# Performance work log

Hardware: AMD Instinct MI355X
Metric: run time of the kernel (lower is better)

## Reference

```python
"""Two layers of a hybrid decoder trunk with four parallel token mixers merged by
Griffin-style per-channel sigmoid gates, each layer followed by a SwiGLU FFN.

Per layer (pre-RMSNorm residual block):
  h  = RMSNorm(x)
  z  = h @ W_in   (single combined projection, columns partitioned among all
                   head groups of all mixers plus the four branch gates)
  A: DSA-style sparse attention (lightning indexer -> top-k key gather, QK-norm, NoPE)
  B: multi-scale causal pooling mixer (PoolFormer style, windows 2/4/8/16)
  C: chunked causal spatial-gating MLP (gMLP style, chunks of 128)
  D: stick-breaking attention (strictly causal, log-space cumulative sums)
  each branch -> D_MODEL via its own projection, merged as sum_n sigmoid(g_n) * y_n,
  then one output projection; x = x + merged
  x = x + SwiGLU(RMSNorm(x))

Input x: (BATCH, SEQ, D_MODEL) float32.  Output: (BATCH, SEQ, D_MODEL).
"""
import jax, jax.numpy as jnp
from jax import lax
import numpy as np

D_MODEL = 1024
BATCH = 4
SEQ = 4096
DEPTH = 2

N_BRANCH = 4
MIX_WIDTH = D_MODEL // N_BRANCH
EPS = 1e-6
Q_BLOCK = 128

A_HEAD_DIM = 64
A_HEADS = MIX_WIDTH // A_HEAD_DIM
IDX_HEADS = 8
IDX_DIM = 32
TOPK_MAX = 256

POOL_WINDOWS = (2, 4, 8, 16)
POOL_GROUPS = len(POOL_WINDOWS)
POOL_GROUP_DIM = MIX_WIDTH // POOL_GROUPS

GMLP_CHUNK = 128
GMLP_GROUPS = 4
GMLP_GROUP_DIM = MIX_WIDTH // GMLP_GROUPS

SB_HEAD_DIM = 64
SB_HEADS = MIX_WIDTH // SB_HEAD_DIM

D_FF = ((8 * D_MODEL + 3 * 256 - 1) // (3 * 256)) * 256

SPLIT_SIZES = (
    MIX_WIDTH, MIX_WIDTH, MIX_WIDTH,
    IDX_HEADS * IDX_DIM,
    IDX_DIM,
    IDX_HEADS,
    MIX_WIDTH,
    MIX_WIDTH, MIX_WIDTH,
    MIX_WIDTH, MIX_WIDTH, MIX_WIDTH,
    N_BRANCH * D_MODEL,
)
D_IN = sum(SPLIT_SIZES)


def _split_points():
    return [int(c) for c in np.cumsum(np.array(SPLIT_SIZES))[:-1]]


def rms_norm(x, g):
    xf = x.astype(jnp.float32)
    y = xf * lax.rsqrt(jnp.mean(xf * xf, axis=-1, keepdims=True) + EPS)
    return (y * g.astype(jnp.float32)).astype(x.dtype)


def layer_norm(x, g):
    xf = x.astype(jnp.float32)
    mu = jnp.mean(xf, axis=-1, keepdims=True)
    xc = xf - mu
    y = xc * lax.rsqrt(jnp.mean(xc * xc, axis=-1, keepdims=True) + EPS)
    return (y * g.astype(jnp.float32)).astype(x.dtype)


def sparse_indexed_attention(q, k, v, q_idx, k_idx, w_idx, q_norm, k_norm):
    """q,k,v: (B,S,H,Dh); q_idx: (B,S,HI,DI); k_idx: (B,S,DI); w_idx: (B,S,HI).
    Indexer I[t,s] = sum_h w[t,h] relu(q_idx[t,h].k_idx[s]) over causal s<=t;
    each query keeps the top-k keys (k = min(256, L/4)) and attends over the gathered keys."""
    B, S, H, Dh = q.shape
    topk = min(TOPK_MAX, S // 4)
    q = rms_norm(q, q_norm)
    k = rms_norm(k, k_norm)
    scale = Dh ** -0.5
    n_blocks = S // Q_BLOCK
    s_pos = jnp.arange(S)
    k_idx_f = k_idx.astype(jnp.float32)

    def block(i):
        start = i * Q_BLOCK
        qb = lax.dynamic_slice_in_dim(q, start, Q_BLOCK, axis=1)
        qib = lax.dynamic_slice_in_dim(q_idx, start, Q_BLOCK, axis=1).astype(jnp.float32)
        wb = lax.dynamic_slice_in_dim(w_idx, start, Q_BLOCK, axis=1).astype(jnp.float32)
        t_pos = start + jnp.arange(Q_BLOCK)
        head_scores = jax.nn.relu(jnp.einsum('bthd,bsd->bths', qib, k_idx_f))
        idx_score = jnp.einsum('bth,bths->bts', wb, head_scores)
        causal = s_pos[None, :] <= t_pos[:, None]
        idx_score = jnp.where(causal[None], idx_score, -jnp.inf)
        _, sel = lax.top_k(idx_score, topk)
        valid = sel <= t_pos[None, :, None]
        k_sel = jax.vmap(lambda kk, ii: kk[ii])(k, sel)
        v_sel = jax.vmap(lambda vv, ii: vv[ii])(v, sel)
        logits = jnp.einsum('bthd,btkhd->bhtk', qb, k_sel).astype(jnp.float32) * scale
        logits = jnp.where(valid[:, None], logits, -jnp.inf)
        p = jax.nn.softmax(logits, axis=-1).astype(v.dtype)
        return jnp.einsum('bhtk,btkhd->bthd', p, v_sel)

    out = lax.map(block, jnp.arange(n_blocks))
    return out.transpose(1, 0, 2, 3, 4).reshape(B, S, H * Dh)


def multiscale_pool(p, w_grp, scale):
    """p: (B,S,MIX_WIDTH). Group g: causal trailing mean over POOL_WINDOWS[g]
    positions (clipped at the sequence start) minus the token, per-group linear map,
    per-channel scale."""
    B, S, _ = p.shape
    pg = p.reshape(B, S, POOL_GROUPS, POOL_GROUP_DIM).astype(jnp.float32)
    csum = jnp.pad(jnp.cumsum(pg, axis=1), ((0, 0), (1, 0), (0, 0), (0, 0)))
    pos = jnp.arange(S)
    means = []
    for g, w in enumerate(POOL_WINDOWS):
        lo_idx = jnp.maximum(pos + 1 - w, 0)
        cnt = jnp.minimum(pos + 1, w).astype(jnp.float32)
        means.append((csum[:, 1:, g] - csum[:, lo_idx, g]) / cnt[None, :, None])
    pooled = jnp.stack(means, axis=2) - pg
    y = jnp.einsum('bsgc,gcd->bsgd', pooled, w_grp.astype(jnp.float32))
    return (y.reshape(B, S, MIX_WIDTH) * scale.astype(jnp.float32)).astype(p.dtype)


def chunked_spatial_gating(u, v, ln_g, w_s, b_s):
    """u, v: (B,S,MIX_WIDTH). Within chunks of GMLP_CHUNK positions:
    u * (tril(W_s[g]) @ LN(v)_g + b_g) per head group g."""
    B, S, _ = v.shape
    v = layer_norm(v, ln_g)
    vg = v.reshape(B, S // GMLP_CHUNK, GMLP_CHUNK, GMLP_GROUPS, GMLP_GROUP_DIM)
    mask = jnp.tril(jnp.ones((GMLP_CHUNK, GMLP_CHUNK), dtype=w_s.dtype))
    mixed = jnp.einsum('gts,bnsgd->bntgd', w_s * mask[None], vg)
    mixed = mixed + b_s.T[None, None, :, :, None]
    return u * mixed.reshape(B, S, MIX_WIDTH)


def stick_breaking_attention(q, k, v):
    """q,k,v: (B,S,H,Dh). A[t,s] = beta_ts * prod_{s<j<t}(1 - beta_tj), s < t,
    beta = sigmoid(q.k / sqrt(Dh)), computed in log space with reverse cumulative sums."""
    B, S, H, Dh = q.shape
    scale = Dh ** -0.5
    n_blocks = S // Q_BLOCK
    s_pos = jnp.arange(S)

    def block(i):
        start = i * Q_BLOCK
        qb = lax.dynamic_slice_in_dim(q, start, Q_BLOCK, axis=1)
        t_pos = start + jnp.arange(Q_BLOCK)
        z = jnp.einsum('bthd,bshd->bhts', qb, k).astype(jnp.float32) * scale
        strict = (s_pos[None, :] < t_pos[:, None])[None, None]
        log_1m = jnp.where(strict, jax.nn.log_sigmoid(-z), 0.0)
        tail = lax.cumsum(log_1m, axis=3, reverse=True) - log_1m
        a = jnp.where(strict, jnp.exp(jax.nn.log_sigmoid(z) + tail), 0.0)
        return jnp.einsum('bhts,bshd->bthd', a.astype(v.dtype), v)

    out = lax.map(block, jnp.arange(n_blocks))
    return out.transpose(1, 0, 2, 3, 4).reshape(B, S, H * Dh)


def hybrid_mixer(h, w_in, q_norm, k_norm, pool_w, pool_scale,
                 gm_norm, gm_ws, gm_b, w_branch, w_out):
    B, S, _ = h.shape
    z = h @ w_in
    (aq, ak, av, iq, ik, iw, pin, gu, gv, sq, sk, sv, gl) = jnp.split(z, _split_points(), axis=-1)
    o_a = sparse_indexed_attention(
        aq.reshape(B, S, A_HEADS, A_HEAD_DIM), ak.reshape(B, S, A_HEADS, A_HEAD_DIM),
        av.reshape(B, S, A_HEADS, A_HEAD_DIM), iq.reshape(B, S, IDX_HEADS, IDX_DIM),
        ik, iw, q_norm, k_norm)
    o_b = multiscale_pool(pin, pool_w, pool_scale)
    o_c = chunked_spatial_gating(jax.nn.gelu(gu), jax.nn.gelu(gv), gm_norm, gm_ws, gm_b)
    o_d = stick_breaking_attention(
        sq.reshape(B, S, SB_HEADS, SB_HEAD_DIM), sk.reshape(B, S, SB_HEADS, SB_HEAD_DIM),
        sv.reshape(B, S, SB_HEADS, SB_HEAD_DIM))
    o = jnp.stack([o_a, o_b, o_c, o_d], axis=2)
    proj = jnp.einsum('bsnw,nwd->bsnd', o, w_branch)
    gate = jax.nn.sigmoid(gl.astype(jnp.float32)).reshape(B, S, N_BRANCH, D_MODEL)
    merged = jnp.sum(gate.astype(proj.dtype) * proj, axis=2)
    return merged @ w_out


def swiglu_ffn(h, w_gate, w_up, w_down):
    return (jax.nn.silu(h @ w_gate) * (h @ w_up)) @ w_down


def setup_inputs(seed: int = 0) -> dict:
    key = jax.random.key(seed)
    ks = jax.random.split(key, 17)
    f32 = jnp.float32

    def nrm(k, shape, s):
        return jax.random.normal(k, shape, f32) * s

    return {
        "x": nrm(ks[0], (BATCH, SEQ, D_MODEL), 1.0),
        "mix_norm": 1.0 + nrm(ks[1], (DEPTH, D_MODEL), 0.05),
        "w_in": nrm(ks[2], (DEPTH, D_MODEL, D_IN), D_MODEL ** -0.5),
        "attn_q_norm": 1.0 + nrm(ks[3], (DEPTH, A_HEAD_DIM), 0.05),
        "attn_k_norm": 1.0 + nrm(ks[4], (DEPTH, A_HEAD_DIM), 0.05),
        "pool_w": nrm(ks[5], (DEPTH, POOL_GROUPS, POOL_GROUP_DIM, POOL_GROUP_DIM), POOL_GROUP_DIM ** -0.5),
        "pool_scale": 1.0 + nrm(ks[6], (DEPTH, MIX_WIDTH), 0.05),
        "gmlp_norm": 1.0 + nrm(ks[7], (DEPTH, MIX_WIDTH), 0.05),
        "gmlp_w_s": nrm(ks[8], (DEPTH, GMLP_GROUPS, GMLP_CHUNK, GMLP_CHUNK), GMLP_CHUNK ** -0.5),
        "gmlp_b": 1.0 + nrm(ks[9], (DEPTH, GMLP_GROUPS, GMLP_CHUNK), 0.1),
        "w_branch": nrm(ks[10], (DEPTH, N_BRANCH, MIX_WIDTH, D_MODEL), MIX_WIDTH ** -0.5),
        "w_out": nrm(ks[11], (DEPTH, D_MODEL, D_MODEL), D_MODEL ** -0.5),
        "ffn_norm": 1.0 + nrm(ks[12], (DEPTH, D_MODEL), 0.05),
        "w_ffn_gate": nrm(ks[13], (DEPTH, D_MODEL, D_FF), D_MODEL ** -0.5),
        "w_ffn_up": nrm(ks[14], (DEPTH, D_MODEL, D_FF), D_MODEL ** -0.5),
        "w_ffn_down": nrm(ks[15], (DEPTH, D_FF, D_MODEL), D_FF ** -0.5),
    }


def reference(x, mix_norm, w_in, attn_q_norm, attn_k_norm, pool_w, pool_scale,
              gmlp_norm, gmlp_w_s, gmlp_b, w_branch, w_out, ffn_norm,
              w_ffn_gate, w_ffn_up, w_ffn_down):
    for l in range(DEPTH):
        h = rms_norm(x, mix_norm[l])
        x = x + hybrid_mixer(h, w_in[l], attn_q_norm[l], attn_k_norm[l], pool_w[l],
                             pool_scale[l], gmlp_norm[l], gmlp_w_s[l], gmlp_b[l],
                             w_branch[l], w_out[l])
        h = rms_norm(x, ffn_norm[l])
        x = x + swiglu_ffn(h, w_ffn_gate[l], w_ffn_up[l], w_ffn_down[l])
    return x
```

## Files before the change

### kernel.hip

```cpp
#include <hip/hip_runtime.h>
#include <hip/hip_cooperative_groups.h>
#include <cstdio>
#include <cstdint>
namespace pg8 {
#define PG8_LAS __attribute__((address_space(3)))
typedef unsigned short bf16_t;
typedef short bf16x8 __attribute__((ext_vector_type(8)));
typedef float f32x4 __attribute__((ext_vector_type(4)));
typedef unsigned u32x4 __attribute__((ext_vector_type(4)));
constexpr int BM = 256, BK = 64, HALF = 128, HTB = HALF * BK * 2  , STAGE_BYTES = 8 * HTB, NXCD = 8, WGM = 8;

__host__ __device__ __forceinline__ int lds_byte(int r, int c) { const int st = (r >> 4) * 2 + (c >> 5), rr = r & 15, cc = c & 31, ob = rr * 64 + cc * 2; return st * 1024 + (ob ^ (((ob >> 9) & 1) << 5)); }
__host__ __device__ __forceinline__ void stage_rc(int b, int& R, int& C) { const int st = b / 1024, sb = b % 1024, swz = sb ^ (((sb >> 9) & 1) << 5); R = (st >> 1) * 16 + swz / 64; C = (st & 1) * 32 + (swz % 64) / 2; }
__host__ __device__ __forceinline__ int perm32(int rho) { const int n = rho >> 4, i = rho & 15; return 8 * (i >> 2) + 4 * n + (i & 3); }

struct Unit { int pm, pn; };
struct Gemm { const bf16_t* A; const bf16_t* Bt; int M, N, K; };

struct StaticOrder {
    int nM, nN, nwg, G, c;
    __host__ __device__ void init(int M, int N, int G_, int c_) { nM = M / BM; nN = N / BM; nwg = nM * nN; G = G_; c = c_; }
    __host__ __device__ bool next(int i, Unit& u) const {
        const long L = (long)i * G + c; if (L >= nwg) return false;
        int wgid = (int)L; { const int q = nwg / NXCD, r = nwg % NXCD, xcd = wgid % NXCD, off = wgid / NXCD; wgid = (xcd < r ? xcd * (q + 1) : r * (q + 1) + (xcd - r) * q) + off; }
// ... 226 lines not shown
#pragma unroll
                for (int m = 0; m < 4; ++m) { const int row = row0 + ai * 128 + m * 16; const int b = row >> 12, t = row & 4095;
#pragma unroll
                    for (int bj = 0; bj < 2; ++bj)
#pragma unroll
                        for (int n = 0; n < 2; ++n) { const f32x4 v = (acc[ai][bj][m][n] * rr[ai][m]);
#pragma unroll
                            for (int i = 0; i < 4; ++i) T[((size_t)b * 256 + bj * 128 + cl + 4 * n + i) * 4096 + t] = f2bf(v[i]); }
                }
            return;
        }
        if (pn == 10) {
            if (wc == 0) {
#pragma unroll
                for (int ai = 0; ai < 2; ++ai)
#pragma unroll
                    for (int m = 0; m < 4; ++m) { const f32x4 v0 = (acc[ai][0][m][0] * rr[ai][m]), v1 = (acc[ai][0][m][1] * rr[ai][m]);
                        u32x4 w; w.x = cvt_pk_bf16(v0[0], v0[1]); w.y = cvt_pk_bf16(v0[2], v0[3]); w.z = cvt_pk_bf16(v1[0], v1[1]); w.w = cvt_pk_bf16(v1[2], v1[3]);
                        *(u32x4*)(IK + (size_t)(row0 + ai * 128 + m * 16) * 32 + 8 * fq) = w; }
            } else if (wc == 1 && fq == 0) {
#pragma unroll
                for (int ai = 0; ai < 2; ++ai)
#pragma unroll
                    for (int m = 0; m < 4; ++m) { float* p = IW + (size_t)(row0 + ai * 128 + m * 16) * 8; *(f32x4*)p = (acc[ai][0][m][0] * rr[ai][m]); *(f32x4*)(p + 4) = (acc[ai][0][m][1] * rr[ai][m]); }
            }
            return;
        }
        {
            bf16_t* T = pn == 3 ? IQ : pn == 4 ? PIN : pn == 5 ? GU : pn == 6 ? GV : pn == 7 ? SQ : SK;
            const bool act = (pn == 5 || pn == 6); const float sc = pn == 7 ? 0.125f : 1.f;
#pragma unroll
            for (int ai = 0; ai < 2; ++ai)
#pragma unroll
                for (int m = 0; m < 4; ++m) { bf16_t* rp = T + (size_t)(row0 + ai * 128 + m * 16) * 256 + cl;
#pragma unroll
                    for (int bj = 0; bj < 2; ++bj) { f32x4 v0 = (acc[ai][bj][m][0] * rr[ai][m]) * sc, v1 = (acc[ai][bj][m][1] * rr[ai][m]) * sc;
                        if (act) {
#pragma unroll
                            for (int i = 0; i < 4; ++i) { v0[i] = gelu_tanh(v0[i]); v1[i] = gelu_tanh(v1[i]); } }
                        u32x4 w; w.x = cvt_pk_bf16(v0[0], v0[1]); w.y = cvt_pk_bf16(v0[2], v0[3]); w.z = cvt_pk_bf16(v1[0], v1[1]); w.w = cvt_pk_bf16(v1[2], v1[3]);
                        *(u32x4*)(rp + bj * 128) = w; }
                }
        }
    }
};

struct EpiMerge {
    static constexpr bool PERM = true, AFTER_DRAIN = false, HOOK = true;
    const unsigned char* G; bf16_t* MG;
    __device__ __forceinline__ void hook(f32x4 (&acc)[2][2][4][2], const Unit& u, int s, int wr, int wc, int fr, int fq) const {
        const int row0 = u.pm * 256 + wr * 64 + fr; const int col0 = u.pn * 256 + wc * 32 + 8 * fq;
        const unsigned char* gp0 = G + (size_t)row0 * 4096 + s * 1024 + col0;
#pragma unroll
        for (int ai = 0; ai < 2; ++ai)
#pragma unroll
            for (int m = 0; m < 4; ++m) {
#pragma unroll
                for (int bj = 0; bj < 2; ++bj) { const unsigned char* gp = gp0 + (size_t)(ai * 128 + m * 16) * 4096 + bj * 128;
                    const u32x2 ga = *(const u32x2*)gp, gb = *(const u32x2*)(gp + 1024);
#pragma unroll
                    for (int i = 0; i < 4; ++i) {
                        const float a0 = fmaxf((float)((ga.x >> (8 * i)) & 255u), 1.f), b0 = fmaxf((float)((gb.x >> (8 * i)) & 255u), 1.f);
                        const float a1 = fmaxf((float)((ga.y >> (8 * i)) & 255u), 1.f), b1 = fmaxf((float)((gb.y >> (8 * i)) & 255u), 1.f);
                        acc[ai][bj][m][0][i] *= a0 * __builtin_amdgcn_rcpf(b0); acc[ai][bj][m][1][i] *= a1 * __builtin_amdgcn_rcpf(b1); }
                }
                asm volatile("" ::: "memory"); }
    }
    __device__ __forceinline__ void operator()(const f32x4 (&acc)[2][2][4][2], const Unit& u, int wr, int wc, int fr, int fq) const {
        const int row0 = u.pm * 256 + wr * 64 + fr; const int col0 = u.pn * 256 + wc * 32 + 8 * fq;
        const unsigned char* gp0 = G + (size_t)row0 * 4096 + 3 * 1024 + col0; bf16_t* mp0 = MG + (size_t)row0 * 1024 + col0;
#pragma unroll
        for (int ai = 0; ai < 2; ++ai)
#pragma unroll
            for (int m = 0; m < 4; ++m) {
#pragma unroll
                for (int bj = 0; bj < 2; ++bj) { const size_t ro = (size_t)(ai * 128 + m * 16);
                    const u32x2 gb = *(const u32x2*)(gp0 + ro * 4096 + bj * 128);
                    f32x4 v0 = acc[ai][bj][m][0], v1 = acc[ai][bj][m][1];
#pragma unroll
                    for (int i = 0; i < 4; ++i) { v0[i] *= fmaxf((float)((gb.x >> (8 * i)) & 255u), 1.f) * (1.f / 255.f); v1[i] *= fmaxf((float)((gb.y >> (8 * i)) & 255u), 1.f) * (1.f / 255.f); }
                    u32x4 w; w.x = cvt_pk_bf16(v0[0], v0[1]); w.y = cvt_pk_bf16(v0[2], v0[3]); w.z = cvt_pk_bf16(v1[0], v1[1]); w.w = cvt_pk_bf16(v1[2], v1[3]);
                    *(u32x4*)(mp0 + ro * 1024 + bj * 128) = w; }
                asm volatile("" ::: "memory"); }
    }
};

struct EpiResid {
    static constexpr bool PERM = true, AFTER_DRAIN = false, HOOK = false;
    const float* base; float* out; bf16_t* XB; float* SS; int stat;
    __device__ __forceinline__ void operator()(const f32x4 (&acc)[2][2][4][2], const Unit& u, int wr, int wc, int fr, int fq) const {
        const int row0 = u.pm * 256 + wr * 64 + fr; const int col0 = u.pn * 256 + wc * 32 + 8 * fq;
#pragma unroll
        for (int ai = 0; ai < 2; ++ai)
#pragma unroll
            for (int m = 0; m < 4; ++m) { const int row = row0 + ai * 128 + m * 16; const size_t off = (size_t)row * 1024 + col0; float ssum = 0.f;
#pragma unroll
                for (int bj = 0; bj < 2; ++bj) { const f32x4 b0 = *(const f32x4*)(base + off + bj * 128), b1 = *(const f32x4*)(base + off + bj * 128 + 4);
                    const f32x4 o0 = b0 + acc[ai][bj][m][0], o1 = b1 + acc[ai][bj][m][1];
                    *(f32x4*)(out + off + bj * 128) = o0; *(f32x4*)(out + off + bj * 128 + 4) = o1;
                    if (stat) { u32x4 w; w.x = cvt_pk_bf16(o0[0], o0[1]); w.y = cvt_pk_bf16(o0[2], o0[3]); w.z = cvt_pk_bf16(o1[0], o1[1]); w.w = cvt_pk_bf16(o1[2], o1[3]);
                        *(u32x4*)(XB + off + bj * 128) = w;
                        ssum += ((o0[0] * o0[0] + o0[1] * o0[1]) + (o0[2] * o0[2] + o0[3] * o0[3])) + ((o1[0] * o1[0] + o1[1] * o1[1]) + (o1[2] * o1[2] + o1[3] * o1[3])); } }
                if (stat) { ssum += __shfl_xor(ssum, 16); ssum += __shfl_xor(ssum, 32); if (fq == 0) atomicAdd(SS + row, ssum); }
                asm volatile("" ::: "memory"); }
    }
};

struct EpiSwiGLU {
    static constexpr bool PERM = true, AFTER_DRAIN = false, HOOK = false;
    bf16_t* ACT; const float* SS;
    __device__ __forceinline__ void operator()(const f32x4 (&acc)[2][2][4][2], const Unit& u, int wr, int wc, int fr, int fq) const {
        const int row0 = u.pm * 256 + wr * 64 + fr; const int f0 = u.pn * 128 + wc * 32 + 8 * fq;
#pragma unroll
        for (int ai = 0; ai < 2; ++ai)
#pragma unroll
            for (int m = 0; m < 4; ++m) { f32x4 r[2]; const float rs = __builtin_amdgcn_rsqf(SS[row0 + ai * 128 + m * 16] * (1.f / 1024.f) + EPSN);
#pragma unroll
                for (int n = 0; n < 2; ++n) { const f32x4 g = acc[ai][0][m][n] * rs, up = acc[ai][1][m][n] * rs;
#pragma unroll
                    for (int i = 0; i < 4; ++i) r[n][i] = g[i] * sigmoidf_(g[i]) * up[i]; }
                u32x4 w; w.x = cvt_pk_bf16(r[0][0], r[0][1]); w.y = cvt_pk_bf16(r[0][2], r[0][3]); w.z = cvt_pk_bf16(r[1][0], r[1][1]); w.w = cvt_pk_bf16(r[1][2], r[1][3]);
                *(u32x4*)(ACT + (size_t)(row0 + ai * 128 + m * 16) * DFF + f0) = w; }
    }
};

__device__ __forceinline__ void cvt_item(const float* src, int ld, int col0, int nvalid, int K, bf16_t* WT, int dst_row0, int kb, LAS float* scr, int lane, const float* rs = nullptr) {
    const int k0 = 64 * kb, c = lane & 31;
#pragma unroll 8
    for (int i = 0; i < 32; ++i) { const int kk = 2 * i + (lane >> 5); float v = 0.f; if (c < nvalid) v = src[(size_t)(k0 + kk) * ld + col0 + c]; if (rs) v *= rs[k0 + kk]; scr[kk * 33 + c] = v; }
    LDS_WAIT();
    const int c8 = lane & 7;
#pragma unroll
    for (int j = 0; j < 4; ++j) { const int n = (lane >> 3) + 8 * j; const LAS float* s = scr + (8 * c8) * 33 + n;
        u32x4 o; o.x = cvt_pk_bf16(s[0 * 33], s[1 * 33]); o.y = cvt_pk_bf16(s[2 * 33], s[3 * 33]); o.z = cvt_pk_bf16(s[4 * 33], s[5 * 33]); o.w = cvt_pk_bf16(s[6 * 33], s[7 * 33]);
        *(u32x4*)(WT + (size_t)(dst_row0 + n) * K + k0 + 8 * c8) = o; }
    LDS_WAIT();
}
__device__ __forceinline__ float wave_sum(float v) {
#pragma unroll
    for (int o = 1; o < 64; o <<= 1) v += __shfl_xor(v, o);
    return v;
}
__device__ __forceinline__ float wave_max(float v) {
#pragma unroll
    for (int o = 1; o < 64; o <<= 1) v = fmaxf(v, __shfl_xor(v, o));
    return v;
}
__device__ __forceinline__ void rmsnorm_rows(const float* xs, const float* gamma, bf16_t* XN, int gw, int ngw, int lane) {
    f32x4 gm[4];
#pragma unroll
    for (int j = 0; j < 4; ++j) gm[j] = *(const f32x4*)(gamma + 4 * lane + 256 * j);
    for (int m = gw; m < M_; m += ngw) {
        const f32x4* xr = (const f32x4*)(xs + (size_t)m * DM) + lane; f32x4 v[4]; float s = 0.f;
#pragma unroll
        for (int j = 0; j < 4; ++j) { v[j] = xr[64 * j]; s += (v[j].x * v[j].x + v[j].y * v[j].y) + (v[j].z * v[j].z + v[j].w * v[j].w); }
        const float r = __builtin_amdgcn_rsqf(wave_sum(s) * (1.f / DM) + EPSN);
        u32x2* o8 = (u32x2*)(XN + (size_t)m * DM) + lane;
#pragma unroll
        for (int j = 0; j < 4; ++j) { const f32x4 y = v[j] * r * gm[j]; o8[64 * j] = (u32x2){cvt_pk_bf16(y.x, y.y), cvt_pk_bf16(y.z, y.w)}; }
    }
}

__device__ __forceinline__ void x_to_bf16_ss(const float* xs, bf16_t* XN, float* SS, int gw, int ngw, int lane) {
    for (int m = gw; m < M_; m += ngw) {
        const f32x4* xr = (const f32x4*)(xs + (size_t)m * DM) + lane; f32x4 v[4]; float s = 0.f;
#pragma unroll
        for (int j = 0; j < 4; ++j) { v[j] = xr[64 * j]; s += (v[j].x * v[j].x + v[j].y * v[j].y) + (v[j].z * v[j].z + v[j].w * v[j].w); }
        s = wave_sum(s);
        u32x2* o8 = (u32x2*)(XN + (size_t)m * DM) + lane;
#pragma unroll
        for (int j = 0; j < 4; ++j) o8[64 * j] = (u32x2){cvt_pk_bf16(v[j].x, v[j].y), cvt_pk_bf16(v[j].z, v[j].w)};
        if (lane == 0) SS[m] = s;
    }
}
struct Ptrs {
    const float *mix_g, *ffn_g, *w_in, *qn, *kn, *pool_w, *pool_scale, *gm_norm, *gm_ws, *gm_b, *w_branch, *w_out, *w_gate, *w_up, *w_down;
};

__device__ __forceinline__ void convert_weights(const Ptrs& P, unsigned char* ws, LAS float* scr, int gw, int ngw, int lane, int gtid, int ngt) {
    bf16_t* WinT = (bf16_t*)(ws + WS_WIN); bf16_t* WbT = (bf16_t*)(ws + WS_WB); bf16_t* WoutT = (bf16_t*)(ws + WS_WOUT); bf16_t* WguT = (bf16_t*)(ws + WS_WGU);
    bf16_t* WdT = (bf16_t*)(ws + WS_WD); bf16_t* WpT = (bf16_t*)(ws + WS_WP); bf16_t* Wtril = (bf16_t*)(ws + WS_WS);
    constexpr int I_A = 216 * 16, I_B = 512, I_C = 512, I_D = 176 * 16, I_E = 32 * 44, I_F = 8, NIT = I_A + I_B + I_C + I_D + I_E + I_F;
    for (int it = gw; it < NIT; it += ngw) {
        int r = it;
        if (r < I_A) { const int rb = r >> 4, kb = r & 15, tile = rb >> 3, sub = rb & 7; int col0, nv = 32;
            if (tile <= 1) col0 = tile * 256 + (sub & 3) * 64 + (sub >> 2) * 32;
            else if (tile == 2) col0 = 512 + sub * 32;
            else if (tile == 3) col0 = 768 + sub * 32;
            else if (tile <= 9) col0 = 1064 + (tile - 4) * 256 + sub * 32;
            else if (tile == 10) { col0 = sub == 0 ? 1024 : 1056; nv = sub == 0 ? 32 : (sub == 1 ? 8 : 0); }
            else col0 = 2600 + (tile - 11) * 256 + sub * 32;
            cvt_item(P.w_in, DIN, col0, nv, 1024, WinT, rb * 32, kb, scr, lane, P.mix_g); continue; }
        r -= I_A;
        if (r < I_B) { const int rb = r >> 4, kb = r & 15; cvt_item(P.w_branch, 1024, rb * 32, 32, 1024, WbT, rb * 32, kb, scr, lane); continue; }
        r -= I_B;
        if (r < I_C) { const int rb = r >> 4, kb = r & 15; cvt_item(P.w_out, 1024, rb * 32, 32, 1024, WoutT, rb * 32, kb, scr, lane); continue; }
        r -= I_C;
        if (r < I_D) { const int rb = r >> 4, kb = r & 15, tile = rb >> 3, sub = rb & 7;
            cvt_item((sub >> 2) ? P.w_up : P.w_gate, DFF, tile * 128 + (sub & 3) * 32, 32, 1024, WguT, rb * 32, kb, scr, lane, P.ffn_g); continue; }
        r -= I_D;
        if (r < I_E) { const int rb = r / 44, kb = r % 44; cvt_item(P.w_down, 1024, rb * 32, 32, DFF, WdT, rb * 32, kb, scr, lane); continue; }
        r -= I_E;
        { const int gp = r >> 1, rb = r & 1; cvt_item(P.pool_w + gp * 4096, 64, rb * 32, 32, 64, WpT + gp * 4096, rb * 32, 0, scr, lane); }
    }
    for (int e = gtid; e < 4 * 128 * 128; e += ngt) { const int s = e & 127, t = (e >> 7) & 127; Wtril[e] = (s <= t) ? f2bf(P.gm_ws[e]) : (unsigned short)0; }
}

__device__ __forceinline__ unsigned mono_key(float s) { const unsigned b = __float_as_uint(s); return b ^ ((unsigned)((int)b >> 31) | 0x80000000u); }

#define wr_lane(dst, sval, ln) asm volatile("s_nop 4\n\tv_writelane_b32 %0, %1, %2\n\ts_nop 1" : "+v"(dst) : "s"(sval), "n"(ln))
template <int NBLK> __device__ __forceinline__ unsigned a1_bisect(const unsigned (&v)[64], int& cpre) {
    unsigned prefix = 0u; cpre = 0;
#pragma unroll 1
    for (int bit = 31; bit >= 0; --bit) {
        const unsigned cand = prefix | (1u << bit);
        int cnt = 0;
#pragma unroll
        for (int blk = 0; blk < NBLK; ++blk) {
            unsigned long long bl[8];
#pragma unroll
            for (int k = 0; k < 8; ++k) bl[k] = __ballot(v[blk * 8 + k] >= cand);
            __builtin_amdgcn_sched_barrier(0);
#pragma unroll
            for (int k = 0; k < 8; ++k) cnt += __builtin_popcountll(bl[k]);
            __builtin_amdgcn_sched_barrier(0);
        }
        if (cnt >= 256) { prefix = cand; cpre = cnt; if (cnt == 256) break; }
    }
    return prefix;
}
constexpr int A1_ROWF = 4100;
__device__ __forceinline__ void phase_a1(unsigned char* lds, const bf16_t* IQ, const bf16_t* IK, const float* IW, unsigned short* MASK, int tid, int bid, int G) {
    const int lane = tid & 63, w = __builtin_amdgcn_readfirstlane(tid >> 6), q = lane & 15, g = lane >> 4;
    unsigned* keys = (unsigned*)lds;
#ifndef REP_A1X
#define REP_A1X 1
#endif
    for (int L2 = bid; L2 < 1024 * REP_A1X; L2 += G) {
        const int L = L2 & 1023;
        const int b = L >> 8, c = L & 255, qg = (b & 1) ? 255 - c : c;
        const int row0 = b * SEQ + qg * 16;
        const int nreg = (qg >> 2) + 1;
        if (qg <= 15) {
#pragma unroll
            for (int half = 0; half < 2; ++half) { const int qq = half * 8 + w; const int t = qg * 16 + qq; unsigned mlo = 0u, mhi = 0u;
#pragma unroll
                for (int r = 0; r < 4; ++r) { const unsigned long long bal = __ballot(64 * r + lane <= t);
                    wr_lane(mlo, (unsigned)bal, r); wr_lane(mhi, (unsigned)(bal >> 32), r); }
                if (lane < nreg) *(u32x2*)(MASK + (size_t)(row0 + qq) * 256 + 4 * lane) = (u32x2){mlo, mhi}; }
            continue;
        }
        unsigned u[128];
        {
            bf16x8 iqf[8]; float wv[8];
#pragma unroll
            for (int h = 0; h < 8; ++h) iqf[h] = *(const bf16x8*)(IQ + (size_t)(row0 + q) * 256 + h * 32 + 8 * g);
            { const f32x4 a = *(const f32x4*)(IW + (size_t)(row0 + q) * 8), bq = *(const f32x4*)(IW + (size_t)(row0 + q) * 8 + 4);
              wv[0] = a[0]; wv[1] = a[1]; wv[2] = a[2]; wv[3] = a[3]; wv[4] = bq[0]; wv[5] = bq[1]; wv[6] = bq[2]; wv[7] = bq[3]; }
#pragma unroll
            for (int blk = 0; blk < 4; ++blk) {
                if (64 * blk + w <= qg) {
                    bf16x8 kf[8];
#pragma unroll
                    for (int ii = 0; ii < 8; ++ii) { const int kt = 8 * (8 * blk + ii) + w; kf[ii] = *(const bf16x8*)(IK + (size_t)(b * SEQ + kt * 16 + q) * 32 + 8 * g); }
#pragma unroll
                    for (int ii = 0; ii < 8; ++ii) { const int i = 8 * blk + ii; const int kt = 8 * i + w;
                        f32x4 s = {0.f, 0.f, 0.f, 0.f};
#pragma unroll
                        for (int h = 0; h < 8; ++h) { const f32x4 a = mfma16(kf[ii], iqf[h], (f32x4){0.f, 0.f, 0.f, 0.f});
#pragma unroll
                            for (int j = 0; j < 4; ++j) s[j] = __builtin_fmaf(wv[h], fmaxf(a[j], 0.f), s[j]); }
#pragma unroll
                        for (int j = 0; j < 4; ++j) { unsigned uu = mono_key(s[j]); if (kt > qg || (kt == qg && (4 * g + j) > q)) uu = 0u; u[4 * i + j] = uu; }
                    }
                } else {
#pragma unroll
                    for (int r = 0; r < 32; ++r) u[32 * blk + r] = 0u;
                }
            }
        }
#pragma unroll 1
        for (int half = 0; half < 2; ++half) {
            if ((q >> 3) == half) {
                unsigned* krow = keys + (q & 7) * A1_ROWF + 4 * g;
#pragma unroll
                for (int i = 0; i < 32; ++i) { const int kt = 8 * i + w; *(u32x4*)(krow + kt * 16) = (u32x4){u[4 * i], u[4 * i + 1], u[4 * i + 2], u[4 * i + 3]}; }
            }
            __syncthreads();
            {
                const int qq = half * 8 + w; const unsigned* krow = keys + w * A1_ROWF + lane;
                unsigned v[64];
#pragma unroll
                for (int blk = 0; blk < 8; ++blk) {
                    if (nreg > blk * 8) {
#pragma unroll
                        for (int r = blk * 8; r < blk * 8 + 8; ++r) v[r] = krow[64 * r];
                    } else {
#pragma unroll
                        for (int r = blk * 8; r < blk * 8 + 8; ++r) v[r] = 0u;
                    }
                }
#ifndef REP_BIS
#define REP_BIS 1
#endif
                unsigned prefix; int cpre = 0;
#pragma unroll 1
                for (int rb_ = 0; rb_ < REP_BIS; ++rb_)
                switch ((nreg + 7) >> 3) {
                    case 1: prefix = a1_bisect<1>(v, cpre); break; case 2: prefix = a1_bisect<2>(v, cpre); break; case 3: prefix = a1_bisect<3>(v, cpre); break; case 4: prefix = a1_bisect<4>(v, cpre); break;
                    case 5: prefix = a1_bisect<5>(v, cpre); break; case 6: prefix = a1_bisect<6>(v, cpre); break; case 7: prefix = a1_bisect<7>(v, cpre); break; default: prefix = a1_bisect<8>(v, cpre); break;
                }
                const unsigned thr = prefix > 1u ? prefix : 1u;
                unsigned mlo = 0u, mhi = 0u;
                if (cpre == 256) {
#pragma unroll
                    for (int r = 0; r < 64; ++r) { const unsigned long long bal = __ballot(v[r] >= thr); wr_lane(mlo, (unsigned)bal, r); wr_lane(mhi, (unsigned)(bal >> 32), r); }
                } else {
                    int rem = 256;
#pragma unroll
                    for (int r = 0; r < 64; ++r) rem -= __builtin_popcountll(__ballot(v[r] > thr));
#pragma unroll
                    for (int r = 0; r < 64; ++r) { unsigned long long bal = __ballot(v[r] > thr); unsigned long long eq = __ballot(v[r] == thr);
                        const int ne = __builtin_popcountll(eq);
                        if (ne <= rem) { bal |= eq; rem -= ne; }
                        else { while (rem > 0) { const unsigned long long low = eq & (0ull - eq); bal |= low; eq ^= low; --rem; } }
                        wr_lane(mlo, (unsigned)bal, r); wr_lane(mhi, (unsigned)(bal >> 32), r); }
                }
                if (lane < nreg) *(u32x2*)(MASK + (size_t)(row0 + qq) * 256 + 4 * lane) = (u32x2){mlo, mhi};
            }
            __syncthreads();
// ... 133 lines not shown
                for (int k4 = 0; k4 < 16; ++k4) { const f32x4 gm = *(const f32x4*)(gamma + gp * 64 + 4 * k4);
#pragma unroll
                    for (int i = 0; i < 4; ++i) LT[(4 * k4 + i) * 136 + row] = f2bf((x[4 * k4 + i] - mean) * rstd * gm[i]); }
            }
        }
        __syncthreads();
        {
            f32x4 acc[4];
#pragma unroll
            for (int d = 0; d < 4; ++d) acc[d] = (f32x4){0.f, 0.f, 0.f, 0.f};
            const int t = 16 * w + q; const int nsb = ((16 * w + 15) >> 5) + 1;
            for (int sb = 0; sb < nsb; ++sb) {
                const bf16x8 bfr = *(const bf16x8*)(Wtril + ((size_t)gp * 128 + t) * 128 + sb * 32 + 8 * g4);
#pragma unroll
                for (int d = 0; d < 4; ++d) { const bf16x8 afr = *(const bf16x8*)(LT + (d * 16 + q) * 136 + sb * 32 + 8 * g4); acc[d] = mfma16(afr, bfr, acc[d]); }
            }
            const float bias = gbias[gp * 128 + t];
#pragma unroll
            for (int d = 0; d < 4; ++d) { const size_t eo = (size_t)(R0 + t) * 256 + gp * 64 + d * 16 + 4 * g4; const u32x2 uu = *(const u32x2*)(GU + eo);
                const float r0 = bflo(uu.x) * (acc[d][0] + bias), r1 = bfhi(uu.x) * (acc[d][1] + bias), r2 = bflo(uu.y) * (acc[d][2] + bias), r3 = bfhi(uu.y) * (acc[d][3] + bias);
                *(u32x2*)(OC + (size_t)(R0 + t) * 1024 + gp * 64 + d * 16 + 4 * g4) = (u32x2){cvt_pk_bf16(r0, r1), cvt_pk_bf16(r2, r3)}; }
        }
        __syncthreads();
    }
}

__device__ __forceinline__ void sb_tile(const f32x4 z, int kbase, int tq, int g, float& carry, float (&a)[4]) {
    float lm[4]; bool msk[4];
#pragma unroll
    for (int j = 0; j < 4; ++j) { msk[j] = (kbase + 4 * g + j) >= tq;
        const float e = __builtin_amdgcn_exp2f(-fabsf(z[j]) * LOG2E); const float sp = fmaxf(z[j], 0.f) + __builtin_amdgcn_logf(1.f + e) * LN2;
        lm[j] = msk[j] ? 0.f : -sp; }
    const float suf2 = lm[3], suf1 = lm[3] + lm[2], suf0 = suf1 + lm[1]; const float T = suf0 + lm[0];
    const float x16 = __shfl_xor(T, 16); const float Pp = T + x16; const float Qq = __shfl_xor(Pp, 32);
    const float Sg = ((g & 1) ? 0.f : x16) + ((g & 2) ? 0.f : Qq);
    const float base = carry + Sg;
    const float tl[4] = {base + suf0, base + suf1, base + suf2, base};
#pragma unroll
    for (int j = 0; j < 4; ++j) a[j] = msk[j] ? 0.f : __builtin_amdgcn_exp2f((z[j] + lm[j] + tl[j]) * LOG2E);
    carry += Pp + Qq;
}
__device__ __forceinline__ void phase_d(const bf16_t* SQ, bf16_t* OD, const bf16_t* SK, const bf16_t* VTS, int gw, int ngw, int lane) {
    const int q = lane & 15, g = lane >> 4;
    for (int L = gw; L < 2048; L += ngw) {
        const int qg = L & 255, bh = L >> 8, b0 = bh >> 2, h = bh & 3;
        const int tq = qg * 16 + q;
        bf16x8 qf[2][2]; f32x4 o[2][4]; float carry[2] = {0.f, 0.f};
#pragma unroll
        for (int u = 0; u < 2; ++u) { const int row0 = (b0 + 2 * u) * SEQ + qg * 16;
#pragma unroll
            for (int hf = 0; hf < 2; ++hf) qf[u][hf] = *(const bf16x8*)(SQ + (size_t)(row0 + q) * 256 + h * 64 + hf * 32 + 8 * g);
#pragma unroll
            for (int d = 0; d < 4; ++d) o[u][d] = (f32x4){0.f, 0.f, 0.f, 0.f}; }
        for (int pp = qg >> 1; pp >= 0; --pp) {
            const int kt0 = 2 * pp, kt1 = kt0 + 1;
            bf16x8 kc[2][4]; u32x2 vc[2][8];
#pragma unroll
            for (int u = 0; u < 2; ++u) { const int b = b0 + 2 * u;
                const bf16_t* kb = SK + (size_t)(b * SEQ + kt0 * 16 + q) * 256 + h * 64 + 8 * g;
#pragma unroll
                for (int i = 0; i < 4; ++i) kc[u][i] = *(const bf16x8*)(kb + (size_t)(i >> 1) * 16 * 256 + (i & 1) * 32);
                const bf16_t* vb = VTS + (size_t)(b * 256 + h * 64 + q) * SEQ + kt0 * 16 + 4 * g;
#pragma unroll
                for (int d = 0; d < 4; ++d) { vc[u][2 * d] = *(const u32x2*)(vb + (size_t)d * 16 * SEQ); vc[u][2 * d + 1] = *(const u32x2*)(vb + (size_t)d * 16 * SEQ + 16); } }
            float a0[2][4], a1[2][4];
#pragma unroll
            for (int u = 0; u < 2; ++u) {
                if (kt1 <= qg) {
                    f32x4 z = mfma16(kc[u][2], qf[u][0], (f32x4){0.f, 0.f, 0.f, 0.f}); z = mfma16(kc[u][3], qf[u][1], z);
                    sb_tile(z, kt1 * 16, tq, g, carry[u], a1[u]);
                } else {
#pragma unroll
                    for (int j = 0; j < 4; ++j) a1[u][j] = 0.f;
                }
            }
#pragma unroll
            for (int u = 0; u < 2; ++u) {
                f32x4 z = mfma16(kc[u][0], qf[u][0], (f32x4){0.f, 0.f, 0.f, 0.f}); z = mfma16(kc[u][1], qf[u][1], z);
                sb_tile(z, kt0 * 16, tq, g, carry[u], a0[u]);
            }
#pragma unroll
            for (int u = 0; u < 2; ++u) {
                const bf16x8 pf = mk8(cvt_pk_bf16(a0[u][0], a0[u][1]), cvt_pk_bf16(a0[u][2], a0[u][3]), cvt_pk_bf16(a1[u][0], a1[u][1]), cvt_pk_bf16(a1[u][2], a1[u][3]));
#pragma unroll
                for (int d = 0; d < 4; ++d) o[u][d] = mfma16(mk8(vc[u][2 * d].x, vc[u][2 * d].y, vc[u][2 * d + 1].x, vc[u][2 * d + 1].y), pf, o[u][d]);
            }
            if (__all(carry[0] < -104.f && carry[1] < -104.f)) break;
        }
#pragma unroll
        for (int u = 0; u < 2; ++u) { const int row0 = (b0 + 2 * u) * SEQ + qg * 16;
#pragma unroll
            for (int d = 0; d < 4; ++d) *(u32x2*)(OD + (size_t)(row0 + q) * 1024 + h * 64 + d * 16 + 4 * g) = (u32x2){cvt_pk_bf16(o[u][d][0], o[u][d][1]), cvt_pk_bf16(o[u][d][2], o[u][d][3])}; }
    }
}

#define XB_TMO      128
#define XB_XCNT(j)  (256  + 64 * (j))
#define XB_XSUB(j)  (1280 + 64 * (j))
#define XB_XGEN(j)  (2304 + 64 * (j))
#define XB_TOP      3328
#define XB_TOPGEN   3392
#define XCD_BAR_WORDS 3456
#define XB_SPIN_CAP (1u << 18)

__device__ __forceinline__ unsigned xb_ld(unsigned* p)              { return __hip_atomic_load(p, __ATOMIC_RELAXED, __HIP_MEMORY_SCOPE_AGENT); }
__device__ __forceinline__ unsigned xb_add(unsigned* p, unsigned v) { return __hip_atomic_fetch_add(p, v, __ATOMIC_RELAXED, __HIP_MEMORY_SCOPE_AGENT); }
__device__ __forceinline__ unsigned xb_xcc_id() { return (unsigned)__builtin_amdgcn_s_getreg((3 << 11) | 20) & 0xFu; }
#define XB_SPIN(cond, bar) do { unsigned _sp = 0; while (cond) { __builtin_amdgcn_s_sleep(1); \
    if ((++_sp & 255u) == 0u) { if (xb_ld(&(bar)[XB_TMO])) break; if (_sp > XB_SPIN_CAP) { atomicAdd(&(bar)[XB_TMO], 1u); break; } } } } while (0)

struct XcdBarrier {
    unsigned* bar; unsigned x;
    volatile LAS unsigned* st;
};

__device__ __forceinline__ XcdBarrier xcd_barrier_post(unsigned* bar, volatile LAS unsigned* st) {
    XcdBarrier b; b.bar = bar; b.x = xb_xcc_id(); b.st = st;
    if (threadIdx.x == 0) (void)xb_add(&bar[XB_XCNT(b.x)], 1u);
    return b;
}
__device__ __forceinline__ void xcd_barrier_complete(unsigned* bar, unsigned x, unsigned& nloc, unsigned& nx) {
    const unsigned G = gridDim.x * gridDim.y * gridDim.z;
    unsigned sum, cnt, mine, sp = 0u;
    for (;;) {
        sum = 0u; cnt = 0u; mine = 0u;
#pragma unroll
        for (unsigned j = 0; j < 16; ++j) { const unsigned c = xb_ld(&bar[XB_XCNT(j)]); sum += c; cnt += (c > 0u) ? 1u : 0u; mine = (j == x) ? c : mine; }
        if (sum == G) break;
        __builtin_amdgcn_s_sleep(1);
        if ((++sp & 255u) == 0u) { if (xb_ld(&bar[XB_TMO])) break; if (sp > XB_SPIN_CAP) { atomicAdd(&bar[XB_TMO], 1u); break; } }
    }
    nloc = mine > 0u ? mine : 1u; nx = cnt > 0u ? cnt : 1u;
}

__device__ __forceinline__ void xcd_barrier(const XcdBarrier& b) {
    asm volatile("s_waitcnt vmcnt(0)" ::: "memory");
    __syncthreads();
    if (threadIdx.x == 0) {
        unsigned* bar = b.bar;
        __builtin_amdgcn_s_waitcnt(0);
        unsigned nloc = b.st[0], nx = b.st[1];
// ... 221 lines not shown
```

Measured before the change: 2.001 ms.

## Batch global loads ahead of compute in epilogues, indexer, and stick-breaking loops

Restructures several device routines so their global loads are issued as a batch into registers before the arithmetic that consumes them. This covers the merge and residual epilogues, the weight conversion, and the x-to-bf16 pass, which now handles four rows per wave. The indexer and stick-breaking attention loops now prefetch the next key/value tile into registers while the current one is computed. The goal is more memory-level parallelism and hidden load latency. The cost is higher register pressure, which could lower occupancy or cause spills.

```diff
diff --git a/kernel.hip b/kernel.hip
--- a/kernel.hip
+++ b/kernel.hip
@@ -302,36 +302,45 @@
         const int row0 = u.pm * 256 + wr * 64 + fr; const int col0 = u.pn * 256 + wc * 32 + 8 * fq;
         const unsigned char* gp0 = G + (size_t)row0 * 4096 + s * 1024 + col0;
 #pragma unroll
-        for (int ai = 0; ai < 2; ++ai)
-#pragma unroll
-            for (int m = 0; m < 4; ++m) {
-#pragma unroll
-                for (int bj = 0; bj < 2; ++bj) { const unsigned char* gp = gp0 + (size_t)(ai * 128 + m * 16) * 4096 + bj * 128;
-                    const u32x2 ga = *(const u32x2*)gp, gb = *(const u32x2*)(gp + 1024);
+        for (int ai = 0; ai < 2; ++ai) {
+            u32x2 ga[4][2], gb[4][2];
+#pragma unroll
+            for (int m = 0; m < 4; ++m)
+#pragma unroll
+                for (int bj = 0; bj < 2; ++bj) { const unsigned char* gp = gp0 + (size_t)(ai * 128 + m * 16) * 4096 + bj * 128; ga[m][bj] = *(const u32x2*)gp; gb[m][bj] = *(const u32x2*)(gp + 1024); }
+#pragma unroll
+            for (int m = 0; m < 4; ++m)
+#pragma unroll
+                for (int bj = 0; bj < 2; ++bj)
 #pragma unroll
                     for (int i = 0; i < 4; ++i) {
-                        const float a0 = fmaxf((float)((ga.x >> (8 * i)) & 255u), 1.f), b0 = fmaxf((float)((gb.x >> (8 * i)) & 255u), 1.f);
-                        const float a1 = fmaxf((float)((ga.y >> (8 * i)) & 255u), 1.f), b1 = fmaxf((float)((gb.y >> (8 * i)) & 255u), 1.f);
+                        const float a0 = fmaxf((float)((ga[m][bj].x >> (8 * i)) & 255u), 1.f), b0 = fmaxf((float)((gb[m][bj].x >> (8 * i)) & 255u), 1.f);
+                        const float a1 = fmaxf((float)((ga[m][bj].y >> (8 * i)) & 255u), 1.f), b1 = fmaxf((float)((gb[m][bj].y >> (8 * i)) & 255u), 1.f);
                         acc[ai][bj][m][0][i] *= a0 * __builtin_amdgcn_rcpf(b0); acc[ai][bj][m][1][i] *= a1 * __builtin_amdgcn_rcpf(b1); }
-                }
-                asm volatile("" ::: "memory"); }
+            asm volatile("" ::: "memory");
+        }
     }
     __device__ __forceinline__ void operator()(const f32x4 (&acc)[2][2][4][2], const Unit& u, int wr, int wc, int fr, int fq) const {
         const int row0 = u.pm * 256 + wr * 64 + fr; const int col0 = u.pn * 256 + wc * 32 + 8 * fq;
         const unsigned char* gp0 = G + (size_t)row0 * 4096 + 3 * 1024 + col0; bf16_t* mp0 = MG + (size_t)row0 * 1024 + col0;
+        u32x2 gb[2][4][2];
 #pragma unroll
         for (int ai = 0; ai < 2; ++ai)
 #pragma unroll
-            for (int m = 0; m < 4; ++m) {
-#pragma unroll
-                for (int bj = 0; bj < 2; ++bj) { const size_t ro = (size_t)(ai * 128 + m * 16);
-                    const u32x2 gb = *(const u32x2*)(gp0 + ro * 4096 + bj * 128);
+            for (int m = 0; m < 4; ++m)
+#pragma unroll
+                for (int bj = 0; bj < 2; ++bj) gb[ai][m][bj] = *(const u32x2*)(gp0 + (size_t)(ai * 128 + m * 16) * 4096 + bj * 128);
+#pragma unroll
+        for (int ai = 0; ai < 2; ++ai)
+#pragma unroll
+            for (int m = 0; m < 4; ++m)
+#pragma unroll
+                for (int bj = 0; bj < 2; ++bj) { const size_t ro = (size_t)(ai * 128 + m * 16); const u32x2 g2 = gb[ai][m][bj];
                     f32x4 v0 = acc[ai][bj][m][0], v1 = acc[ai][bj][m][1];
 #pragma unroll
-                    for (int i = 0; i < 4; ++i) { v0[i] *= fmaxf((float)((gb.x >> (8 * i)) & 255u), 1.f) * (1.f / 255.f); v1[i] *= fmaxf((float)((gb.y >> (8 * i)) & 255u), 1.f) * (1.f / 255.f); }
+                    for (int i = 0; i < 4; ++i) { v0[i] *= fmaxf((float)((g2.x >> (8 * i)) & 255u), 1.f) * (1.f / 255.f); v1[i] *= fmaxf((float)((g2.y >> (8 * i)) & 255u), 1.f) * (1.f / 255.f); }
                     u32x4 w; w.x = cvt_pk_bf16(v0[0], v0[1]); w.y = cvt_pk_bf16(v0[2], v0[3]); w.z = cvt_pk_bf16(v1[0], v1[1]); w.w = cvt_pk_bf16(v1[2], v1[3]);
                     *(u32x4*)(mp0 + ro * 1024 + bj * 128) = w; }
-                asm volatile("" ::: "memory"); }
     }
 };
 
@@ -341,18 +350,24 @@
     __device__ __forceinline__ void operator()(const f32x4 (&acc)[2][2][4][2], const Unit& u, int wr, int wc, int fr, int fq) const {
         const int row0 = u.pm * 256 + wr * 64 + fr; const int col0 = u.pn * 256 + wc * 32 + 8 * fq;
 #pragma unroll
-        for (int ai = 0; ai < 2; ++ai)
+        for (int ai = 0; ai < 2; ++ai) {
+            f32x4 pre[4][2][2];
+#pragma unroll
+            for (int m = 0; m < 4; ++m) { const size_t off = (size_t)(row0 + ai * 128 + m * 16) * 1024 + col0;
+#pragma unroll
+                for (int bj = 0; bj < 2; ++bj) { pre[m][bj][0] = *(const f32x4*)(base + off + bj * 128); pre[m][bj][1] = *(const f32x4*)(base + off + bj * 128 + 4); } }
 #pragma unroll
             for (int m = 0; m < 4; ++m) { const int row = row0 + ai * 128 + m * 16; const size_t off = (size_t)row * 1024 + col0; float ssum = 0.f;
 #pragma unroll
-                for (int bj = 0; bj < 2; ++bj) { const f32x4 b0 = *(const f32x4*)(base + off + bj * 128), b1 = *(const f32x4*)(base + off + bj * 128 + 4);
-                    const f32x4 o0 = b0 + acc[ai][bj][m][0], o1 = b1 + acc[ai][bj][m][1];
+                for (int bj = 0; bj < 2; ++bj) {
+                    const f32x4 o0 = pre[m][bj][0] + acc[ai][bj][m][0], o1 = pre[m][bj][1] + acc[ai][bj][m][1];
                     *(f32x4*)(out + off + bj * 128) = o0; *(f32x4*)(out + off + bj * 128 + 4) = o1;
                     if (stat) { u32x4 w; w.x = cvt_pk_bf16(o0[0], o0[1]); w.y = cvt_pk_bf16(o0[2], o0[3]); w.z = cvt_pk_bf16(o1[0], o1[1]); w.w = cvt_pk_bf16(o1[2], o1[3]);
                         *(u32x4*)(XB + off + bj * 128) = w;
                         ssum += ((o0[0] * o0[0] + o0[1] * o0[1]) + (o0[2] * o0[2] + o0[3] * o0[3])) + ((o1[0] * o1[0] + o1[1] * o1[1]) + (o1[2] * o1[2] + o1[3] * o1[3])); } }
-                if (stat) { ssum += __shfl_xor(ssum, 16); ssum += __shfl_xor(ssum, 32); if (fq == 0) atomicAdd(SS + row, ssum); }
-                asm volatile("" ::: "memory"); }
+                if (stat) { ssum += __shfl_xor(ssum, 16); ssum += __shfl_xor(ssum, 32); if (fq == 0) atomicAdd(SS + row, ssum); } }
+            asm volatile("" ::: "memory");
+        }
     }
 };
 
@@ -376,8 +391,15 @@
 
 __device__ __forceinline__ void cvt_item(const float* src, int ld, int col0, int nvalid, int K, bf16_t* WT, int dst_row0, int kb, LAS float* scr, int lane, const float* rs = nullptr) {
     const int k0 = 64 * kb, c = lane & 31;
-#pragma unroll 8
-    for (int i = 0; i < 32; ++i) { const int kk = 2 * i + (lane >> 5); float v = 0.f; if (c < nvalid) v = src[(size_t)(k0 + kk) * ld + col0 + c]; if (rs) v *= rs[k0 + kk]; scr[kk * 33 + c] = v; }
+    float vv[32];
+#pragma unroll
+    for (int i = 0; i < 32; ++i) { const int kk = 2 * i + (lane >> 5); vv[i] = (c < nvalid) ? src[(size_t)(k0 + kk) * ld + col0 + c] : 0.f; }
+    if (rs) {
+#pragma unroll
+        for (int i = 0; i < 32; ++i) vv[i] *= rs[k0 + 2 * i + (lane >> 5)];
+    }
+#pragma unroll
+    for (int i = 0; i < 32; ++i) scr[(2 * i + (lane >> 5)) * 33 + c] = vv[i];
     LDS_WAIT();
     const int c8 = lane & 7;
 #pragma unroll
@@ -412,15 +434,21 @@
 }
 
 __device__ __forceinline__ void x_to_bf16_ss(const float* xs, bf16_t* XN, float* SS, int gw, int ngw, int lane) {
-    for (int m = gw; m < M_; m += ngw) {
-        const f32x4* xr = (const f32x4*)(xs + (size_t)m * DM) + lane; f32x4 v[4]; float s = 0.f;
-#pragma unroll
-        for (int j = 0; j < 4; ++j) { v[j] = xr[64 * j]; s += (v[j].x * v[j].x + v[j].y * v[j].y) + (v[j].z * v[j].z + v[j].w * v[j].w); }
-        s = wave_sum(s);
-        u32x2* o8 = (u32x2*)(XN + (size_t)m * DM) + lane;
-#pragma unroll
-        for (int j = 0; j < 4; ++j) o8[64 * j] = (u32x2){cvt_pk_bf16(v[j].x, v[j].y), cvt_pk_bf16(v[j].z, v[j].w)};
-        if (lane == 0) SS[m] = s;
+    for (int m0 = gw * 4; m0 < M_; m0 += ngw * 4) {
+        f32x4 v[4][4];
+#pragma unroll
+        for (int r = 0; r < 4; ++r) { const f32x4* xr = (const f32x4*)(xs + (size_t)(m0 + r) * DM) + lane;
+#pragma unroll
+            for (int j = 0; j < 4; ++j) v[r][j] = xr[64 * j]; }
+#pragma unroll
+        for (int r = 0; r < 4; ++r) { float s = 0.f;
+#pragma unroll
+            for (int j = 0; j < 4; ++j) s += (v[r][j].x * v[r][j].x + v[r][j].y * v[r][j].y) + (v[r][j].z * v[r][j].z + v[r][j].w * v[r][j].w);
+            s = wave_sum(s);
+            u32x2* o8 = (u32x2*)(XN + (size_t)(m0 + r) * DM) + lane;
+#pragma unroll
+            for (int j = 0; j < 4; ++j) o8[64 * j] = (u32x2){cvt_pk_bf16(v[r][j].x, v[r][j].y), cvt_pk_bf16(v[r][j].z, v[r][j].w)};
+            if (lane == 0) SS[m0 + r] = s; }
     }
 }
 struct Ptrs {
@@ -507,14 +535,21 @@
             for (int h = 0; h < 8; ++h) iqf[h] = *(const bf16x8*)(IQ + (size_t)(row0 + q) * 256 + h * 32 + 8 * g);
             { const f32x4 a = *(const f32x4*)(IW + (size_t)(row0 + q) * 8), bq = *(const f32x4*)(IW + (size_t)(row0 + q) * 8 + 4);
               wv[0] = a[0]; wv[1] = a[1]; wv[2] = a[2]; wv[3] = a[3]; wv[4] = bq[0]; wv[5] = bq[1]; wv[6] = bq[2]; wv[7] = bq[3]; }
-#pragma unroll
-            for (int blk = 0; blk < 4; ++blk) {
-                if (64 * blk + w <= qg) {
-                    bf16x8 kf[8];
-#pragma unroll
-                    for (int ii = 0; ii < 8; ++ii) { const int kt = 8 * (8 * blk + ii) + w; kf[ii] = *(const bf16x8*)(IK + (size_t)(b * SEQ + kt * 16 + q) * 32 + 8 * g); }
-#pragma unroll
-                    for (int ii = 0; ii < 8; ++ii) { const int i = 8 * blk + ii; const int kt = 8 * i + w;
+            bf16x8 kfn[4];
+#pragma unroll
+            for (int ii = 0; ii < 4; ++ii) kfn[ii] = *(const bf16x8*)(IK + (size_t)(b * SEQ + (8 * ii + w) * 16 + q) * 32 + 8 * g);
+#pragma unroll
+            for (int blk = 0; blk < 8; ++blk) {
+                if (32 * blk + w <= qg) {
+                    bf16x8 kf[4];
+#pragma unroll
+                    for (int ii = 0; ii < 4; ++ii) kf[ii] = kfn[ii];
+                    if (blk < 7) {
+#pragma unroll
+                        for (int ii = 0; ii < 4; ++ii) { const int kt = 8 * (4 * (blk + 1) + ii) + w; kfn[ii] = *(const bf16x8*)(IK + (size_t)(b * SEQ + kt * 16 + q) * 32 + 8 * g); }
+                    }
+#pragma unroll
+                    for (int ii = 0; ii < 4; ++ii) { const int i = 4 * blk + ii; const int kt = 8 * i + w;
                         f32x4 s = {0.f, 0.f, 0.f, 0.f};
 #pragma unroll
                         for (int h = 0; h < 8; ++h) { const f32x4 a = mfma16(kf[ii], iqf[h], (f32x4){0.f, 0.f, 0.f, 0.f});
@@ -525,7 +560,7 @@
                     }
                 } else {
 #pragma unroll
-                    for (int r = 0; r < 32; ++r) u[32 * blk + r] = 0u;
+                    for (int r = 0; r < 16; ++r) u[16 * blk + r] = 0u;
                 }
             }
         }
@@ -765,17 +800,23 @@
             for (int hf = 0; hf < 2; ++hf) qf[u][hf] = *(const bf16x8*)(SQ + (size_t)(row0 + q) * 256 + h * 64 + hf * 32 + 8 * g);
 #pragma unroll
             for (int d = 0; d < 4; ++d) o[u][d] = (f32x4){0.f, 0.f, 0.f, 0.f}; }
+        bf16x8 kn[2][4]; u32x2 vn[2][8];
+#define D_LOAD(ppx) do { const int k0_ = (ppx) * 32; _Pragma("unroll") for (int u = 0; u < 2; ++u) { const int b = b0 + 2 * u; \
+                const bf16_t* kb = SK + (size_t)(b * SEQ + k0_ + q) * 256 + h * 64 + 8 * g; \
+                _Pragma("unroll") for (int i = 0; i < 4; ++i) kn[u][i] = *(const bf16x8*)(kb + (size_t)(i >> 1) * 16 * 256 + (i & 1) * 32); \
+                const bf16_t* vb = VTS + (size_t)(b * 256 + h * 64 + q) * SEQ + k0_ + 4 * g; \
+                _Pragma("unroll") for (int d = 0; d < 4; ++d) { vn[u][2 * d] = *(const u32x2*)(vb + (size_t)d * 16 * SEQ); vn[u][2 * d + 1] = *(const u32x2*)(vb + (size_t)d * 16 * SEQ + 16); } } } while (0)
+        D_LOAD(qg >> 1);
         for (int pp = qg >> 1; pp >= 0; --pp) {
             const int kt0 = 2 * pp, kt1 = kt0 + 1;
             bf16x8 kc[2][4]; u32x2 vc[2][8];
 #pragma unroll
-            for (int u = 0; u < 2; ++u) { const int b = b0 + 2 * u;
-                const bf16_t* kb = SK + (size_t)(b * SEQ + kt0 * 16 + q) * 256 + h * 64 + 8 * g;
-#pragma unroll
-                for (int i = 0; i < 4; ++i) kc[u][i] = *(const bf16x8*)(kb + (size_t)(i >> 1) * 16 * 256 + (i & 1) * 32);
-                const bf16_t* vb = VTS + (size_t)(b * 256 + h * 64 + q) * SEQ + kt0 * 16 + 4 * g;
-#pragma unroll
-                for (int d = 0; d < 4; ++d) { vc[u][2 * d] = *(const u32x2*)(vb + (size_t)d * 16 * SEQ); vc[u][2 * d + 1] = *(const u32x2*)(vb + (size_t)d * 16 * SEQ + 16); } }
+            for (int u = 0; u < 2; ++u) {
+#pragma unroll
+                for (int i = 0; i < 4; ++i) kc[u][i] = kn[u][i];
+#pragma unroll
+                for (int i = 0; i < 8; ++i) vc[u][i] = vn[u][i]; }
+            D_LOAD(pp > 0 ? pp - 1 : 0);
             float a0[2][4], a1[2][4];
 #pragma unroll
             for (int u = 0; u < 2; ++u) {
@@ -800,6 +841,7 @@
             }
             if (__all(carry[0] < -104.f && carry[1] < -104.f)) break;
         }
+#undef D_LOAD
 #pragma unroll
         for (int u = 0; u < 2; ++u) { const int row0 = (b0 + 2 * u) * SEQ + qg * 16;
 #pragma unroll
```

Result: faster. 1.902 ms (-5.0%).
